# Kernel tuning notes

Measured on AMD Instinct MI355X. Metric: run time of the kernel, lower is better.

## Reference

```python
import math
import jax, jax.numpy as jnp
from jax import lax
import numpy as np

D_MODEL = 1024
BATCH = 8
SEQ = 2048
DEPTH = 2
DEC_BATCH = 128
DEC_SEQ = 8
PAST_LEN = 16384

MIX_W = D_MODEL // 2
N_BRANCH = 4
RET_HEADS = 4
RET_DK = MIX_W // RET_HEADS
RET_DV = MIX_W // RET_HEADS
RET_CHUNK = 64
ROPE_BASE = 10000.0
SSD_HEADDIM = 64
SSD_HEADS = MIX_W // SSD_HEADDIM
SSD_GROUPS = 2
SSD_HPG = SSD_HEADS // SSD_GROUPS
SSD_STATE = 128
SSD_CONV = 4
SSD_CHUNK = 64
SSD_CONV_DIM = MIX_W + 2 * SSD_GROUPS * SSD_STATE
HG_HEADS = 4
HG_DK = MIX_W // HG_HEADS
HG_DV = MIX_W // HG_HEADS
HG_CHUNK = 64
S5_GROUP = 16
S5_GROUPS = MIX_W // S5_GROUP
S5_STATE = 64
D_FF = 4 * D_MODEL
GATE_COLS = N_BRANCH * D_MODEL
IN_COLS = 4 * MIX_W + (MIX_W + SSD_CONV_DIM + SSD_HEADS) + 4 * MIX_W + MIX_W + GATE_COLS
EPS = 1e-6


def _rmsnorm(x, g):
    xf = x.astype(jnp.float32)
    y = xf * lax.rsqrt(jnp.mean(xf * xf, axis=-1, keepdims=True) + EPS)
    return (y * g.astype(jnp.float32)).astype(x.dtype)


def _head_groupnorm(o, g):
    mu = jnp.mean(o, axis=-1, keepdims=True)
    var = jnp.mean(jnp.square(o - mu), axis=-1, keepdims=True)
    return (o - mu) * lax.rsqrt(var + EPS) * g.astype(jnp.float32)


def _chunk_len(L, c):
    return c if L % c == 0 else L


def _to_chunks(a, c):
    B, L = a.shape[:2]
    return jnp.moveaxis(a.reshape((B, L // c, c) + a.shape[2:]), 1, 0)


def _from_chunks(a):
    a = jnp.moveaxis(a, 0, 1)
    return a.reshape((a.shape[0], a.shape[1] * a.shape[2]) + a.shape[3:])


def _masked_exp(mask, seg):
    return jnp.where(mask, jnp.exp(jnp.where(mask, seg, 0.0)), 0.0)


def _rope(x, pos):
    half = x.shape[-1] // 2
    inv = ROPE_BASE ** (-jnp.arange(half, dtype=jnp.float32) / half)
    ang = pos.astype(jnp.float32)[:, None] * inv[None, :]
    cos = jnp.cos(ang)[None, :, None, :]
    sin = jnp.sin(ang)[None, :, None, :]
    x1, x2 = x[..., :half], x[..., half:]
    return jnp.concatenate([x1 * cos - x2 * sin, x1 * sin + x2 * cos], axis=-1)


def _retention(q, k, v, pos, s0):
    L = q.shape[1]
    c = _chunk_len(L, RET_CHUNK)
    q = _rope(q, pos)
    k = _rope(k, pos) * (RET_DK ** -0.5)
    log_g = jnp.log(1.0 - 2.0 ** (-5.0 - jnp.arange(RET_HEADS, dtype=jnp.float32)))
    idx = jnp.arange(c, dtype=jnp.float32)
    diff = idx[:, None] - idx[None, :]
    dmat = jnp.where(diff >= 0, jnp.exp(log_g[:, None, None] * jnp.maximum(diff, 0.0)), 0.0)
    q_dec = jnp.exp(log_g[None, :] * (idx[:, None] + 1.0))
    k_dec = jnp.exp(log_g[None, :] * (c - 1.0 - idx[:, None]))
    chunk_dec = jnp.exp(log_g * c)

    def step(S, blk):
        qc, kc, vc = blk
        att = jnp.einsum('bihd,bjhd->bhij', qc, kc) * dmat
        o = jnp.einsum('bhij,bjhe->bihe', att, vc)
        o = o + jnp.einsum('bihd,bhde->bihe', qc * q_dec[None, :, :, None], S)
        S = S * chunk_dec[None, :, None, None] + jnp.einsum('bjhd,bjhe->bhde', kc * k_dec[None, :, :, None], vc)
        return S, o

    S, o = lax.scan(step, s0, (_to_chunks(q, c), _to_chunks(k, c), _to_chunks(v, c)))
    return _from_chunks(o), S


def _causal_conv(xbc, buf, w, b):
    L = xbc.shape[1]
    full = jnp.concatenate([buf, xbc], axis=1)
    w = w.astype(jnp.float32)
    out = b.astype(jnp.float32) + full[:, 0:L] * w[0]
    for j in range(1, SSD_CONV):
        out = out + full[:, j:j + L] * w[j]
    return jax.nn.silu(out), full[:, -(SSD_CONV - 1):]


def _ssd(x, dt_raw, bm, cm, s0, a_log, dt_bias, d_skip):
    L = x.shape[1]
    c = _chunk_len(L, SSD_CHUNK)
    A = -jnp.exp(a_log.astype(jnp.float32))
    dt = jax.nn.softplus(dt_raw + dt_bias.astype(jnp.float32))
    dA = dt * A
    xdt = x * dt[..., None]
    mask = jnp.tril(jnp.ones((c, c), dtype=bool))

    def step(S, blk):
        xdtc, dAc, bc, cc = blk
        cum = jnp.cumsum(dAc, axis=1)
        cum_t = jnp.moveaxis(cum, 1, -1)
        seg = cum_t[..., :, None] - cum_t[..., None, :]
        lmat = _masked_exp(mask, seg)
        cb = jnp.einsum('bign,bjgn->bgij', cc, bc)
        y = jnp.einsum('bgrij,bjgrp->bigrp', cb[:, :, None] * lmat, xdtc)
        y = y + jnp.einsum('bign,bgrpn->bigrp', cc, S) * jnp.exp(cum)[..., None]
        decay_end = jnp.exp(cum[:, -1:] - cum)
        S = S * jnp.exp(cum[:, -1])[..., None, None] + jnp.einsum('bjgn,bjgrp->bgrpn', bc, xdtc * decay_end[..., None])
        return S, y

    S, y = lax.scan(step, s0, tuple(_to_chunks(a, c) for a in (xdt, dA, bm, cm)))
    y = _from_chunks(y) + x * d_skip.astype(jnp.float32)[..., None]
    return y, S


def _hgrn2(q, f_logit, i, lb, s0):
    L = q.shape[1]
    c = _chunk_len(L, HG_CHUNK)
    q = jax.nn.silu(q)
    f = lb + (1.0 - lb) * jax.nn.sigmoid(f_logit)
    log_f = jnp.log(f)
    k = (1.0 - lb) * jax.nn.sigmoid(-f_logit)
    mask = jnp.tril(jnp.ones((c, c), dtype=bool))[:, :, None, None]

    def step(S, blk):
        qc, kc, ic, lfc = blk
        G = jnp.cumsum(lfc, axis=1)
        seg = G[:, :, None] - G[:, None, :]
        dec = _masked_exp(mask, seg)
        att = jnp.einsum('bijhd,bjhd->bhij', qc[:, :, None] * dec, kc)
        o = jnp.einsum('bhij,bjhe->bihe', att, ic)
        o = o + jnp.einsum('bihd,bhde->bihe', qc * jnp.exp(G), S)
        g_last = G[:, -1]
        S = S * jnp.exp(g_last)[..., None] + jnp.einsum('bjhd,bjhe->bhde', kc * jnp.exp(g_last[:, None] - G), ic)
        return S, o

    S, o = lax.scan(step, s0, tuple(_to_chunks(a, c) for a in (q, k, i, log_f)))
    return _from_chunks(o), S


def _cmul(ar, ai, br, bi):
    return ar * br - ai * bi, ar * bi + ai * br


def _s5_combine(e1, e2):
    a1r, a1i, b1r, b1i = e1
    a2r, a2i, b2r, b2i = e2
    ar, ai = _cmul(a2r, a2i, a1r, a1i)
    br, bi = _cmul(a2r, a2i, b1r, b1i)
    return ar, ai, br + b2r, bi + b2i


def _s5(u, h0_re, h0_im, a_re, a_im, b_re, b_im, c_re, c_im, d, log_dt, w_glu):
    B, L = u.shape[:2]
    a_re, a_im, b_re, b_im, c_re, c_im, d, log_dt = (t.astype(jnp.float32) for t in (a_re, a_im, b_re, b_im, c_re, c_im, d, log_dt))
    dt = jnp.exp(log_dt)[:, None]
    mag = jnp.exp(dt * a_re)
    ab_re, ab_im = mag * jnp.cos(dt * a_im), mag * jnp.sin(dt * a_im)
    den = a_re * a_re + a_im * a_im
    n_re, n_im = ab_re - 1.0, ab_im
    f_re = (n_re * a_re + n_im * a_im) / den
    f_im = (n_im * a_re - n_re * a_im) / den
    bb_re = f_re[..., None] * b_re - f_im[..., None] * b_im
    bb_im = f_re[..., None] * b_im + f_im[..., None] * b_re
    bu_re = jnp.einsum('blgm,gpm->blgp', u, bb_re)
    bu_im = jnp.einsum('blgm,gpm->blgp', u, bb_im)
    i_re, i_im = _cmul(ab_re, ab_im, h0_re, h0_im)
    bu_re = bu_re.at[:, 0].add(i_re)
    bu_im = bu_im.at[:, 0].add(i_im)
    a_re_t = jnp.broadcast_to(ab_re, bu_re.shape)
    a_im_t = jnp.broadcast_to(ab_im, bu_im.shape)
    _, _, h_re, h_im = lax.associative_scan(_s5_combine, (a_re_t, a_im_t, bu_re, bu_im), axis=1)
    y = jnp.einsum('gmp,blgp->blgm', c_re, h_re) - jnp.einsum('gmp,blgp->blgm', c_im, h_im) + d * u
    z = jax.nn.gelu(y.reshape(B, L, MIX_W))
    out = z * jax.nn.sigmoid(jnp.matmul(z, w_glu.astype(jnp.float32)))
    return out, h_re[:, -1], h_im[:, -1]


def _layer(x, st, p, lb, pos):
    B, L, _ = x.shape
    h = _rmsnorm(x, p['g_pre_mix'])
    proj = jnp.matmul(h, p['w_in']).astype(jnp.float32)
    sizes = (MIX_W,) * 4 + (MIX_W, SSD_CONV_DIM, SSD_HEADS) + (MIX_W,) * 4 + (MIX_W, GATE_COLS)
    (rq, rk, rv, rg, sz, sxbc, sdt, hq, hf, hi, hg, su, gl) = jnp.split(proj, np.cumsum(sizes)[:-1].tolist(), axis=-1)

    def heads(a, n):
        return a.reshape(B, L, n, a.shape[-1] // n)

    o_ret, s_ret = _retention(heads(rq, RET_HEADS), heads(rk, RET_HEADS), heads(rv, RET_HEADS), pos, st['ret'])
    o_ret = _head_groupnorm(o_ret, p['ret_gn']).reshape(B, L, MIX_W) * jax.nn.silu(rg)

    xbc, conv_new = _causal_conv(sxbc, st['conv'], p['ssd_conv_w'], p['ssd_conv_b'])
    xs, bm, cm = jnp.split(xbc, [MIX_W, MIX_W + SSD_GROUPS * SSD_STATE], axis=-1)
    grp = (SSD_GROUPS, SSD_HPG)
    y, s_ssd = _ssd(xs.reshape(B, L, SSD_GROUPS, SSD_HPG, SSD_HEADDIM), sdt.reshape(B, L, SSD_GROUPS, SSD_HPG),
                    bm.reshape(B, L, SSD_GROUPS, SSD_STATE), cm.reshape(B, L, SSD_GROUPS, SSD_STATE),
                    st['ssd'].reshape(B, SSD_GROUPS, SSD_HPG, SSD_HEADDIM, SSD_STATE),
                    p['ssd_a_log'].reshape(grp), p['ssd_dt_bias'].reshape(grp), p['ssd_d'].reshape(grp))
    y = y.reshape(B, L, MIX_W) * jax.nn.silu(sz)
    o_ssd = _rmsnorm(y.reshape(B, L, SSD_GROUPS, MIX_W // SSD_GROUPS), p['ssd_norm'].reshape(SSD_GROUPS, MIX_W // SSD_GROUPS)).reshape(B, L, MIX_W)
    s_ssd = s_ssd.reshape(B, SSD_HEADS, SSD_HEADDIM, SSD_STATE)

    o_hg, s_hg = _hgrn2(heads(hq, HG_HEADS), heads(hf, HG_HEADS), heads(hi, HG_HEADS), lb.reshape(HG_HEADS, HG_DK), st['hgrn'])
    o_hg = _rmsnorm(o_hg, p['hg_norm']).reshape(B, L, MIX_W) * jax.nn.sigmoid(hg)

# ... rest of the reference not shown
```

## Files before the change

### kernel.hip

```cpp
#include <hip/hip_runtime.h>
#include <hip/hip_cooperative_groups.h>
#include <cstdio>
#include <cstdint>
namespace cg = cooperative_groups;

#ifndef SINGLE_LAUNCH
#define SINGLE_LAUNCH 1
#endif
#ifndef ONLY
#define ONLY -1
#endif
#define EN(k) (ONLY < 0 || ONLY == (k))

typedef unsigned short u16;
using bf16x8 = __attribute__((ext_vector_type(8))) short;
using bf16x4 = __attribute__((ext_vector_type(4))) short;
using f32x4  = __attribute__((ext_vector_type(4))) float;
typedef unsigned u32x4 __attribute__((ext_vector_type(4)));
#define DI __device__ __forceinline__
#define MFMA16(a, b, c) __builtin_amdgcn_mfma_f32_16x16x32_bf16((a), (b), (c), 0, 0, 0)

constexpr int MTOK = 17408;
constexpr int MPR  = 16384;
constexpr int DM   = 1024;
constexpr int NP   = 6272;
constexpr int NIN  = 10368;
constexpr int DFF  = 4096;
constexpr int INC  = 10248;
constexpr int C_RQ = 0, C_RK = 512, C_RV = 1024, C_RG = 1536, C_SZ = 2048, C_SXBC = 2560;
constexpr int C_HQ = 3584, C_HF = 4096, C_HI = 4608, C_HG = 5120, C_SU = 5632, C_SDT = 6144;
constexpr float EPS = 1e-6f;
constexpr int HLD = 1024, WLD1 = 1024, ULD = 4096, WLD4 = 4096, OLD = 2048, ZLD = 512, WLD5 = 512;
constexpr int NITEMS = 160 + 128 * 20;
constexpr int NPHASE = 21;

struct Params {
  const float* in[35];
  float* out;
  u16 *wt_in, *wt_ff1, *wt_ff2, *wt_br, *wt_out, *wt_glu;
  u16 *hb, *pbuf, *obuf, *zs5;
  float* tbuf;
  unsigned* counters;
  unsigned* bar;
  float* ssq;
  u16* slocal;
  float* segdec;
  float* hlocal;
  int nseg, cps;
  size_t o_ret_p, o_ret_s, o_ssd_p, o_ssd_s, o_conv_p, o_conv_s, o_hg_p, o_hg_s, o_s5r_p, o_s5r_s, o_s5i_p, o_s5i_s;
};

DI int tidq() { int t = threadIdx.x; asm volatile("" : "+v"(t)); return t; }
typedef __bf16 bf16v2 __attribute__((ext_vector_type(2)));
typedef float f32v2 __attribute__((ext_vector_type(2)));
DI unsigned pack2(float a, float b) { f32v2 v = {a, b}; return __builtin_bit_cast(unsigned, __builtin_convertvector(v, bf16v2)); }
DI u16 f2bf(float f) { return (u16)(pack2(f, 0.f) & 0xffffu); }
DI float bf2f(u16 h) { return __uint_as_float(((unsigned)h) << 16); }
DI float sigmoidf_(float x) { return 1.f / (1.f + __expf(-x)); }
DI float siluf_(float x) { return x / (1.f + __expf(-x)); }
DI float softplusf_(float x) { return x > 20.f ? x : log1pf(__expf(x)); }
DI float gelu_tanh(float x) {
  float u = 0.7978845608028654f * (x + 0.044715f * x * x * x);
  float e = __expf(2.f * u);
  float th = 1.f - 2.f / (e + 1.f);
  return 0.5f * x * (1.f + th);
}
DI float wave_sum(float v) {
#pragma unroll
  for (int m = 32; m >= 1; m >>= 1) v += __shfl_xor(v, m);
  return v;
}
DI float sum16(float v) {
#pragma unroll
  for (int m = 8; m >= 1; m >>= 1) v += __shfl_xor(v, m);
  return v;
}
DI void sincos_red(float a, float& s, float& c) {
  float n = rintf(a * 0.15915494309189535f);
  float r = fmaf(-n, 6.28125f, a);
  r = fmaf(-n, 1.9353071795864769e-3f, r);
  s = __sinf(r); c = __cosf(r);
}

DI int map_win(int my) {
  if (my < 3584) return my;
  if (my < 6144) return my + 8;
  if (my < 6152) return my - 6144 + 3584;
  if (my < 6272) return -1;
  return my - 120;
}
DI void transpose_tile(const float* __restrict__ src, int src_ld, u16* __restrict__ dst, int dst_ld,
                       int k0, int n0, int mapmode, char* smem) {
  float* tile = (float*)smem;
  const int tid = tidq();
  {
    const int n = tid & 63;
    int sc = n0 + n;
    if (mapmode) sc = map_win(sc);
#pragma unroll
    for (int i = 0; i < 16; ++i) {
      int k = (tid >> 6) + 4 * i;
      float v = (sc >= 0) ? src[(size_t)(k0 + k) * src_ld + sc] : 0.f;
      tile[n * 65 + k] = v;
    }
  }
  __syncthreads();
  {
    const int n = tid >> 2, kc = (tid & 3) * 16;
    unsigned pk[8];
#pragma unroll
    for (int x = 0; x < 8; ++x) pk[x] = pack2(tile[n * 65 + kc + 2 * x], tile[n * 65 + kc + 2 * x + 1]);
    uint4* d = (uint4*)(dst + (size_t)(n0 + n) * dst_ld + k0 + kc);
    d[0] = make_uint4(pk[0], pk[1], pk[2], pk[3]);
    d[1] = make_uint4(pk[4], pk[5], pk[6], pk[7]);
  }
  __syncthreads();
}

__device__ void phase_convert(const Params& p, char* smem) {
  constexpr int PER = 5472;
  for (int t = blockIdx.x; t < 2 * PER; t += gridDim.x) {
    int l = t / PER, r = t % PER;
    if (r < 2592) {
      int nt = r / 16, kt = r % 16;
      transpose_tile(p.in[12] + (size_t)l * DM * INC, INC, p.wt_in + (size_t)l * NIN * WLD1, WLD1, kt * 64, nt * 64, 1, smem);
    } else if (r < 3616) {
      r -= 2592; int nt = r / 16, kt = r % 16;
      transpose_tile(p.in[33] + (size_t)l * DM * DFF, DFF, p.wt_ff1 + (size_t)l * DFF * WLD1, WLD1, kt * 64, nt * 64, 0, smem);
    } else if (r < 4640) {
      r -= 3616; int nt = r / 64, kt = r % 64;
      transpose_tile(p.in[34] + (size_t)l * DFF * DM, DM, p.wt_ff2 + (size_t)l * DM * WLD4, WLD4, kt * 64, nt * 64, 0, smem);
    } else if (r < 4896) {
      r -= 4640; int nt = r / 16, kt = r % 16;
      transpose_tile(p.in[32] + (size_t)l * DM * DM, DM, p.wt_out + (size_t)l * DM * WLD1, WLD1, kt * 64, nt * 64, 0, smem);
    } else if (r < 5408) {
      r -= 4896; int b = r / 128; r %= 128; int nt = r / 8, kt = r % 8;
      transpose_tile(p.in[31] + (size_t)(l * 4 + b) * 512 * DM, DM, p.wt_br + (size_t)(l * 4 + b) * DM * WLD5, WLD5, kt * 64, nt * 64, 0, smem);
    } else {
      r -= 5408; int nt = r / 8, kt = r % 8;
      transpose_tile(p.in[30] + (size_t)l * 512 * 512, 512, p.wt_glu + (size_t)l * 512 * WLD5, WLD5, kt * 64, nt * 64, 0, smem);
    }
  }
}

__device__ void phase_rownorm(const Params& p, bool from_input, const float* __restrict__ t, const float* __restrict__ gpost,
                              const float* __restrict__ gpre, u16* __restrict__ hout) {
  const int lane = tidq() & 63, w = tidq() >> 6;
  float* xbuf = p.out;
  for (int row = blockIdx.x * 4 + w; row < MTOK; row += gridDim.x * 4) {
    const float* xin = from_input ? (row < MPR ? p.in[0] + (size_t)row * DM : p.in[1] + (size_t)(row - MPR) * DM)
                                  : xbuf + (size_t)row * DM;
    float4 x[4];
#pragma unroll
    for (int k = 0; k < 4; ++k) x[k] = *(const float4*)(xin + lane * 4 + 256 * k);
    if (t) {
      float4 tv[4];
      float ss = 0.f;
#pragma unroll
      for (int k = 0; k < 4; ++k) {
        tv[k] = *(const float4*)(t + (size_t)row * DM + lane * 4 + 256 * k);
        ss += tv[k].x * tv[k].x + tv[k].y * tv[k].y + tv[k].z * tv[k].z + tv[k].w * tv[k].w;
      }
      ss = wave_sum(ss);
      float r = rsqrtf(ss * (1.f / DM) + EPS);
#pragma unroll
      for (int k = 0; k < 4; ++k) {
        float4 g = *(const float4*)(gpost + lane * 4 + 256 * k);
        x[k].x += tv[k].x * r * g.x; x[k].y += tv[k].y * r * g.y; x[k].z += tv[k].z * r * g.z; x[k].w += tv[k].w * r * g.w;
      }
    }
#pragma unroll
    for (int k = 0; k < 4; ++k) *(float4*)(xbuf + (size_t)row * DM + lane * 4 + 256 * k) = x[k];
    if (hout) {
      float ss = 0.f;
#pragma unroll
      for (int k = 0; k < 4; ++k) ss += x[k].x * x[k].x + x[k].y * x[k].y + x[k].z * x[k].z + x[k].w * x[k].w;
      ss = wave_sum(ss);
      float r = rsqrtf(ss * (1.f / DM) + EPS);
#pragma unroll
      for (int k = 0; k < 4; ++k) {
        float4 g = *(const float4*)(gpre + lane * 4 + 256 * k);
        uint2 o;
        o.x = pack2(x[k].x * r * g.x, x[k].y * r * g.y);
        o.y = pack2(x[k].z * r * g.z, x[k].w * r * g.w);
        *(uint2*)(hout + (size_t)row * HLD + lane * 4 + 256 * k) = o;
      }
    }
  }
}

DI int swz(int r, int c) { return r * 128 + ((c ^ ((r >> 1) & 7)) << 4); }

#define GEMM_COMPUTE(AS_) do { const char* as_ = (AS_); const char* bs_ = as_ + 16384; \
  _Pragma("unroll") for (int s_ = 0; s_ < 2; ++s_) { \
    bf16x8 af_[4], bfr_[4]; \
    _Pragma("unroll") for (int i_ = 0; i_ < 4; ++i_) af_[i_] = *(const bf16x8*)(as_ + swz(wm * 64 + i_ * 16 + r16, s_ * 4 + quad)); \
    _Pragma("unroll") for (int j_ = 0; j_ < 4; ++j_) bfr_[j_] = *(const bf16x8*)(bs_ + swz(wn * 64 + j_ * 16 + r16, s_ * 4 + quad)); \
    _Pragma("unroll") for (int i_ = 0; i_ < 4; ++i_) \
      _Pragma("unroll") for (int j_ = 0; j_ < 4; ++j_) acc[i_][j_] = MFMA16(bfr_[j_], af_[i_], acc[i_][j_]); \
  } } while (0)

struct Stage { u32x4 a0, a1, a2, a3, b0, b1, b2, b3; };
DI void gload(Stage& s, const u16* ag, const u16* bg, int lda, int ldb, int kt) {
  s.a0 = *(const u32x4*)(ag + (size_t)0 * 32 * lda + kt * 64);
  s.a1 = *(const u32x4*)(ag + (size_t)1 * 32 * lda + kt * 64);
  s.a2 = *(const u32x4*)(ag + (size_t)2 * 32 * lda + kt * 64);
  s.a3 = *(const u32x4*)(ag + (size_t)3 * 32 * lda + kt * 64);
  s.b0 = *(const u32x4*)(bg + (size_t)0 * 32 * ldb + kt * 64);
  s.b1 = *(const u32x4*)(bg + (size_t)1 * 32 * ldb + kt * 64);
  s.b2 = *(const u32x4*)(bg + (size_t)2 * 32 * ldb + kt * 64);
  s.b3 = *(const u32x4*)(bg + (size_t)3 * 32 * ldb + kt * 64);
}
DI void lwrite(const Stage& s, char* d, int lr, int lc) {
  *(u32x4*)(d + swz(lr, lc)) = s.a0;
  *(u32x4*)(d + swz(lr + 32, lc)) = s.a1;
  *(u32x4*)(d + swz(lr + 64, lc)) = s.a2;
  *(u32x4*)(d + swz(lr + 96, lc)) = s.a3;
  *(u32x4*)(d + 16384 + swz(lr, lc)) = s.b0;
  *(u32x4*)(d + 16384 + swz(lr + 32, lc)) = s.b1;
  *(u32x4*)(d + 16384 + swz(lr + 64, lc)) = s.b2;
  *(u32x4*)(d + 16384 + swz(lr + 96, lc)) = s.b3;
}

template <bool DEEP>
DI void gemm_kloop(f32x4 (&acc)[4][4], const u16* __restrict__ A, int lda, const u16* __restrict__ Bt, int ldb,
                   int K, int m0, int n0, char* smem) {
  const int tid = tidq(), lane = tid & 63, w = tid >> 6, wm = w >> 1, wn = w & 1, r16 = lane & 15, quad = lane >> 4;
  const int lr = tid >> 3, lc = tid & 7;
  const u16* ag = A + (size_t)(m0 + lr) * lda + lc * 8;
  const u16* bg = Bt + (size_t)(n0 + lr) * ldb + lc * 8;
  const int nk = K >> 6;
  Stage s0;
  gload(s0, ag, bg, lda, ldb, 0);
  if (DEEP) {
    Stage s1;
    gload(s1, ag, bg, lda, ldb, 1);
    lwrite(s0, smem, lr, lc);
    __syncthreads();
    for (int kt = 0; kt < nk; kt += 2) {
      if (kt + 2 < nk) gload(s0, ag, bg, lda, ldb, kt + 2);
      GEMM_COMPUTE(smem);
      lwrite(s1, smem + 32768, lr, lc);
      __syncthreads();
      if (kt + 3 < nk) gload(s1, ag, bg, lda, ldb, kt + 3);
      GEMM_COMPUTE(smem + 32768);
      if (kt + 2 < nk) lwrite(s0, smem, lr, lc);
      __syncthreads();
    }
  } else {
    lwrite(s0, smem, lr, lc);
    __syncthreads();
    for (int kt = 0; kt < nk; ++kt) {
      const bool more = (kt + 1 < nk);
      if (more) gload(s0, ag, bg, lda, ldb, kt + 1);
      GEMM_COMPUTE(smem + (kt & 1) * 32768);
      if (more) lwrite(s0, smem + ((kt + 1) & 1) * 32768, lr, lc);
      __syncthreads();
    }
  }
}

DI void zero_acc(f32x4 (&acc)[4][4]) {
#pragma unroll
  for (int i = 0; i < 4; ++i)
#pragma unroll
    for (int j = 0; j < 4; ++j) acc[i][j] = f32x4{0.f, 0.f, 0.f, 0.f};
}

enum { EPI_BF16 = 0, EPI_SIG = 1, EPI_RELU2 = 2, EPI_F32 = 3, EPI_GLU = 4 };

template <int EPI>
DI void gemm_epilogue(f32x4 (&acc)[4][4], int m0, int n0, void* outp, int ldc, const u16* aux, int ldaux) {
  const int lane = tidq() & 63, w = tidq() >> 6, wm = w >> 1, wn = w & 1, r16 = lane & 15, quad = lane >> 4;
#pragma unroll
  for (int i = 0; i < 4; ++i) {
    const int m = m0 + wm * 64 + i * 16 + r16;
#pragma unroll
    for (int j = 0; j < 4; ++j) {
      const int n = n0 + wn * 64 + j * 16 + quad * 4;
      f32x4 v = acc[i][j];
      if (EPI == EPI_F32) {
        *(float4*)((float*)outp + (size_t)m * ldc + n) = make_float4(v[0], v[1], v[2], v[3]);
      } else {
        if (EPI == EPI_SIG) {
#pragma unroll
          for (int x = 0; x < 4; ++x) v[x] = sigmoidf_(v[x]);
        } else if (EPI == EPI_RELU2) {
#pragma unroll
          for (int x = 0; x < 4; ++x) { float r = fmaxf(v[x], 0.f); v[x] = r * r; }
        } else if (EPI == EPI_GLU) {
          uint2 zz = *(const uint2*)(aux + (size_t)m * ldaux + n);
          v[0] = bf2f((u16)(zz.x & 0xffff)) * sigmoidf_(v[0]);
          v[1] = bf2f((u16)(zz.x >> 16)) * sigmoidf_(v[1]);
// ... 84 lines not shown
    for (int j = 0; j < 4; ++j) {
      const int n = n0 + wn * 64 + j * 16 + quad * 4;
      uint2 o; o.x = pack2(macc[i][j][0], macc[i][j][1]); o.y = pack2(macc[i][j][2], macc[i][j][3]);
      *(uint2*)(p.hb + (size_t)m * HLD + n) = o;
    }
  }
}

constexpr int QS = 136;
constexpr int TS = 20;
constexpr int OFS = 260;

template <int MODE>
__device__ void run_chain(const Params& p, int l, int seq, int sub, int seg, int pass, char* smem) {
  constexpr int NE = 2;
  const int tid = tidq(), lane = tid & 63, w = tid >> 6, r16 = lane & 15, quad = lane >> 4;
  const bool prompt = seq < 8;
  const int bidx = prompt ? seq : seq - 8;
  const int NB = prompt ? 8 : 128;
  const int L = prompt ? 2048 : 8;
  const int row0 = prompt ? seq * 2048 : MPR + (seq - 8) * 8;
  const int pos0 = prompt ? 0 : 16384;
  const int cps = p.cps;
  const int ch_begin = prompt ? seg * cps : 0;
  const int ch_end = prompt ? ch_begin + cps : 1;
  const bool light = prompt && (pass == 1);
  const bool last_seg = !prompt || (seg == p.nseg - 1);
  const int cid = seq * 12 + MODE * 4 + sub;

  u16* Qa = (u16*)smem;
  u16* Ka = (u16*)(smem + 4352);
  u16* KuT = (u16*)(smem + 8704);
  u16* VaT = (u16*)(smem + 13824);
  u16* VuT = (MODE == 1) ? (u16*)(smem + 24064) : VaT;
  float* Of = (float*)(smem + 34304);
  u16* Raw = (u16*)(smem + 34304);
  u16* Xc = (u16*)(smem + 50944);
  float* tot = (float*)(smem + 55040);
  float* cdec = (float*)(smem + 59136);
  float* dtl = (float*)(smem + 59392);
  float* rsc = (float*)(smem + 59648);
  float* clast = (float*)(smem + 60160);
  float* segacc = (float*)(smem + 60176);

  const float* sin_ = nullptr;
  float* sout = nullptr;
  if (MODE == 0) {
    if (!prompt) sin_ = p.in[2] + (((size_t)l * 128 + bidx) * 4 + sub) * 16384;
    sout = p.out + (prompt ? p.o_ret_p : p.o_ret_s) + (((size_t)l * NB + bidx) * 4 + sub) * 16384;
  } else if (MODE == 2) {
    if (!prompt) sin_ = p.in[5] + (((size_t)l * 128 + bidx) * 4 + sub) * 16384;
    sout = p.out + (prompt ? p.o_hg_p : p.o_hg_s) + (((size_t)l * NB + bidx) * 4 + sub) * 16384;
  } else {
    if (!prompt) sin_ = p.in[3] + (((size_t)l * 128 + bidx) * 8 + sub * 2 + (w >> 1)) * 8192;
    sout = p.out + (prompt ? p.o_ssd_p : p.o_ssd_s) + (((size_t)l * NB + bidx) * 8 + sub * 2 + (w >> 1)) * 8192;
  }

  float lg = 0.f;
  if (MODE == 0) lg = log1pf(-exp2f(-5.f - (float)sub));

  int sbase = (MODE == 1) ? (((w & 1) * 32 + r16) * 128 + quad * 4) : (quad * 512 + w * 32 + r16);
  asm volatile("" : "+v"(sbase));
  f32x4 S[8][NE];
#pragma unroll
  for (int t = 0; t < 8; ++t)
#pragma unroll
    for (int u = 0; u < NE; ++u) {
      if (sin_) {
        if (MODE == 1) {
          S[t][u] = *(const f32x4*)(sin_ + sbase + u * 2048 + t * 16);
        } else {
#pragma unroll
          for (int jj = 0; jj < 4; ++jj) S[t][u][jj] = sin_[sbase + t * 2048 + jj * 128 + u * 16];
        }
      } else {
        S[t][u] = f32x4{0.f, 0.f, 0.f, 0.f};
      }
    }
  if (prompt && pass == 2) {
    for (int r = 0; r < seg; ++r) {
      const uint2* sl = (const uint2*)(p.slocal + (size_t)(cid * (p.nseg - 1) + r) * 16384) + tid;
      const float* sd = p.segdec + (size_t)(cid * 7 + r) * 128;
      float dsc = 1.f;
      if (MODE == 0) dsc = __expf(lg * (float)(16 * cps));
      if (MODE == 1) dsc = __expf(sd[w >> 1]);
#pragma unroll
      for (int t = 0; t < 8; ++t) {
        f32x4 dv = f32x4{dsc, dsc, dsc, dsc};
        if (MODE == 2) {
          f32x4 lv = *(const f32x4*)(sd + t * 16 + quad * 4);
          dv = f32x4{__expf(lv[0]), __expf(lv[1]), __expf(lv[2]), __expf(lv[3])};
        }
#pragma unroll
        for (int u = 0; u < NE; ++u) {
          uint2 pk = sl[(t * NE + u) * 256];
          S[t][u][0] = S[t][u][0] * dv[0] + bf2f((u16)(pk.x & 0xffff));
          S[t][u][1] = S[t][u][1] * dv[1] + bf2f((u16)(pk.x >> 16));
          S[t][u][2] = S[t][u][2] * dv[2] + bf2f((u16)(pk.y & 0xffff));
          S[t][u][3] = S[t][u][3] * dv[3] + bf2f((u16)(pk.y >> 16));
        }
      }
    }
  }

  float lbv = 0.f;
  float hg_tot = 0.f;
  float cprev[2][3];
  float cw[2][4], cb[2];
  int ccidx[2];
  float dt_bias = 0.f, dt_A = 0.f;
  float rinv = 0.f, rcD = 1.f, rsD = 0.f;
  const int gg = sub >> 1, pair = sub & 1;
  if (MODE == 0) {
    rinv = exp2f(-(float)(tid & 63) * (13.287712379549449f / 64.f));
    rsD = __sinf(rinv); rcD = __cosf(rinv);
  }
  if (MODE == 2) {
    if (l == 1) {
      float a0 = p.in[20][sub * 128 + (tid & 127)], a1 = p.in[20][512 + sub * 128 + (tid & 127)];
      float mx = fmaxf(a0, a1);
      float e0 = __expf(a0 - mx), e1 = __expf(a1 - mx);
      lbv = e1 / (e0 + e1);
    }
  }
  if (MODE == 1) {
    if (tid < 32) {
      const int hh = sub * 2 + (tid >> 4);
      dt_A = -__expf(p.in[16][l * 8 + hh]);
      dt_bias = p.in[17][l * 8 + hh];
    }
    if (tid < 2) segacc[tid] = 0.f;
#pragma unroll
    for (int k = 0; k < 2; ++k) {
      int ci = tid + 256 * k;
      int cc = 0;
      if (ci < 128) cc = gg * 256 + pair * 128 + ci;
      else if (ci < 256) cc = 512 + gg * 128 + (ci - 128);
      else cc = 768 + gg * 128 + (ci - 256);
      if (ci >= 384) cc = 0;
      ccidx[k] = cc;
#pragma unroll
      for (int j = 0; j < 4; ++j) cw[k][j] = p.in[14][((size_t)l * 4 + j) * 1024 + cc];
      cb[k] = p.in[15][l * 1024 + cc];
#pragma unroll
      for (int j = 0; j < 3; ++j) {
        float v = 0.f;
        if (!prompt) v = p.in[4][(((size_t)l * 128 + bidx) * 3 + j) * 1024 + cc];
        else if (ch_begin > 0) v = bf2f(p.pbuf[(size_t)(row0 + ch_begin * 16 - 3 + j) * NP + C_SXBC + cc]);
        cprev[k][j] = v;
      }
    }
  }

  const int lt = tid >> 4, lc = tid & 15;
  uint4 r0, r1, r2, g0;
  unsigned rdt = 0;
  const uint4 z4 = make_uint4(0, 0, 0, 0);
  r0 = r1 = r2 = g0 = z4;
  auto load_raw = [&](int ch) {
    const int t0 = ch * 16;
    const int nv = (L - t0 < 16) ? (L - t0) : 16;
    const u16* Pr = p.pbuf + (size_t)(row0 + t0 + lt) * NP;
    r0 = r1 = r2 = g0 = z4;
    rdt = 0;
    if (lt < nv) {
      if (MODE == 0) {
        r0 = *(const uint4*)(Pr + C_RQ + sub * 128 + lc * 8);
        r1 = *(const uint4*)(Pr + C_RK + sub * 128 + lc * 8);
        r2 = *(const uint4*)(Pr + C_RV + sub * 128 + lc * 8);
        g0 = *(const uint4*)(Pr + C_RG + sub * 128 + lc * 8);
      } else if (MODE == 2) {
        r0 = *(const uint4*)(Pr + C_HQ + sub * 128 + lc * 8);
        r1 = *(const uint4*)(Pr + C_HF + sub * 128 + lc * 8);
        r2 = *(const uint4*)(Pr + C_HI + sub * 128 + lc * 8);
        g0 = *(const uint4*)(Pr + C_HG + sub * 128 + lc * 8);
      } else {
        r0 = *(const uint4*)(Pr + C_SXBC + gg * 256 + pair * 128 + lc * 8);
        r1 = *(const uint4*)(Pr + C_SXBC + 512 + gg * 128 + lc * 8);
        r2 = *(const uint4*)(Pr + C_SXBC + 768 + gg * 128 + lc * 8);
        g0 = *(const uint4*)(Pr + C_SZ + gg * 256 + pair * 128 + lc * 8);
        if (lc < 2) rdt = Pr[C_SDT + sub * 2 + lc];
      }
    }
  };
  load_raw(ch_begin);

  for (int ch = ch_begin; ch < ch_end; ++ch) {
    const int t0 = ch * 16;
    const int nvalid = (L - t0 < 16) ? (L - t0) : 16;
    float sscale = 1.f;
    int tidv = threadIdx.x;
    asm volatile("" : "+v"(tidv));
    const int tid = tidv, lane = tid & 63, w = tid >> 6, r16 = lane & 15, quad = lane >> 4, lt = tid >> 4, lc = tid & 15;

    *(uint4*)(Raw + lt * 128 + lc * 8) = r0;
    *(uint4*)(Raw + 2048 + lt * 128 + lc * 8) = r1;
    *(uint4*)(Raw + 4096 + lt * 128 + lc * 8) = r2;
    if (MODE == 1) { if (lc < 2) Raw[6144 + lt * 2 + lc] = (u16)rdt; }
    const uint4 gc0 = g0;
    __syncthreads();
    if (ch + 1 < ch_end) load_raw(ch + 1);

    if (MODE == 0) {
      const int which = tid >> 7, pr = tid & 63, th = (tid >> 6) & 1;
      if (which == 1 || !light) {
        const u16* R = Raw + which * 2048;
        float sn, cs;
        sincos_red((float)(pos0 + t0 + th * 8) * rinv, sn, cs);
#pragma unroll
        for (int x = 0; x < 8; ++x) {
          const int t = th * 8 + x;
          float x1 = bf2f(R[t * 128 + pr]);
          float x2 = bf2f(R[t * 128 + pr + 64]);
          float y1 = x1 * cs - x2 * sn, y2 = x1 * sn + x2 * cs;
          if (which) {
            y1 *= 0.08838834764831845f; y2 *= 0.08838834764831845f;
            Ka[t * QS + pr] = f2bf(y1); Ka[t * QS + pr + 64] = f2bf(y2);
            float kd = __expf(lg * (float)(nvalid - 1 - t));
            KuT[pr * TS + t] = f2bf(y1 * kd);
            KuT[(pr + 64) * TS + t] = f2bf(y2 * kd);
          } else {
            Qa[t * QS + pr] = f2bf(y1); Qa[t * QS + pr + 64] = f2bf(y2);
          }
          float ncs = cs * rcD - sn * rsD;
          sn = sn * rcD + cs * rsD; cs = ncs;
        }
      }
      if (tid < 16) cdec[tid] = lg * (float)(tid + 1);
      sscale = __expf(lg * (float)nvalid);
    } else if (MODE == 2) {
      const int d = tid & 127, th = tid >> 7;
      float cl[8], kk[8], qv[8];
      float c = 0.f;
#pragma unroll
      for (int x = 0; x < 8; ++x) {
        const int t = th * 8 + x;
        kk[x] = 0.f; qv[x] = 0.f;
        if (t < nvalid) {
          float z = bf2f(Raw[2048 + t * 128 + d]);
          float sg = sigmoidf_(z);
          float f = lbv + (1.f - lbv) * sg;
          c += __logf(f);
          kk[x] = (1.f - lbv) * (1.f - sg);
          if (!light) qv[x] = siluf_(bf2f(Raw[t * 128 + d]));
        }
        cl[x] = c;
      }
      tot[th * 128 + d] = c;
      __syncthreads();
      const float c_lo = tot[d];
      const float c_all = c_lo + tot[128 + d];
      const float off = th ? c_lo : 0.f;
#pragma unroll
      for (int x = 0; x < 8; ++x) {
        const int t = th * 8 + x;
        const float ct = off + cl[x];
        if (!light) {
          Qa[t * QS + d] = f2bf(qv[x] * __expf(ct));
          Ka[t * QS + d] = f2bf(kk[x] * __expf(-ct));
        }
        KuT[d * TS + t] = f2bf(kk[x] * __expf(c_all - ct));
      }
      if (th == 0) { rsc[d] = __expf(c_all); hg_tot += c_all; }
    } else {
      if (tid < 32) {
        const int hl = tid >> 4, t = tid & 15;
        float dtv = 0.f, c = 0.f;
        if (t < nvalid) {
          dtv = softplusf_(bf2f(Raw[6144 + t * 2 + hl]) + dt_bias);
          c = dtv * dt_A;
        }
#pragma unroll
        for (int o = 1; o < 16; o <<= 1) {
          float v = __shfl_up(c, o, 16);
          if (t >= o) c += v;
        }
        cdec[hl * 16 + t] = c;
        dtl[hl * 16 + t] = dtv;
        if (t == 15) { clast[hl] = c; segacc[hl] += c; }
      }
      __syncthreads();
#pragma unroll
      for (int k = 0; k < 2; ++k) {
        const int ci = tid + 256 * k;
        if (ci < 256 || (ci < 384 && !light)) {
          const int hl = (ci < 128) ? (ci >> 6) : 0;
          const float cl = clast[hl];
          const u16* R = Raw + ((ci < 128) ? ci : ((ci < 256) ? (2048 + (ci - 128)) : (4096 + (ci - 256))));
#pragma unroll 4
          for (int t = 0; t < 16; ++t) {
            float v = 0.f;
            if (t < nvalid) {
              float raw = bf2f(R[t * 128]);
              float o = cb[k] + cprev[k][0] * cw[k][0] + cprev[k][1] * cw[k][1] + cprev[k][2] * cw[k][2] + raw * cw[k][3];
              cprev[k][0] = cprev[k][1]; cprev[k][1] = cprev[k][2]; cprev[k][2] = raw;
              v = siluf_(o);
            }
            if (ci < 128) {
              float dtv = dtl[hl * 16 + t];
              if (!light) { Xc[t * 128 + ci] = f2bf(v); VaT[ci * TS + t] = f2bf(v * dtv); }
              VuT[ci * TS + t] = f2bf(v * dtv * __expf(cl - cdec[hl * 16 + t]));
            } else if (ci < 256) {
              u16 a = f2bf(v);
              if (!light) Ka[t * QS + (ci - 128)] = a;
              KuT[(ci - 128) * TS + t] = a;
            } else {
              Qa[t * QS + (ci - 256)] = f2bf(v);
            }
          }
        }
      }
    }
    if (MODE != 1) {
      const int e = tid & 127, th = tid >> 7;
#pragma unroll
      for (int x = 0; x < 4; ++x) {
        const int t = th * 8 + 2 * x;
        unsigned lo = Raw[4096 + t * 128 + e], hi = Raw[4096 + (t + 1) * 128 + e];
        *(unsigned*)(VaT + e * TS + t) = lo | (hi << 16);
      }
    }
    __syncthreads();

    {
      const float* cd = cdec + ((MODE == 1) ? (w >> 1) * 16 : 0);
      bf16x8 attA;
      float rr[4];
      bf16x8 qf[4];
      if (!light) {
        f32x4 at = f32x4{0.f, 0.f, 0.f, 0.f};
#pragma unroll
        for (int s = 0; s < 4; ++s) {
          bf16x8 a = *(const bf16x8*)(Ka + r16 * QS + s * 32 + quad * 8);
          bf16x8 b = *(const bf16x8*)(Qa + r16 * QS + s * 32 + quad * 8);
          at = MFMA16(a, b, at);
        }
        float ci_ = (MODE != 2) ? cd[r16] : 0.f;
        float vv[4];
#pragma unroll
        for (int jj = 0; jj < 4; ++jj) {
          int j = quad * 4 + jj;
          float v = at[jj];
          if (MODE != 2) v *= __expf(fminf(ci_ - cd[j], 0.f));
          vv[jj] = (j <= r16) ? v : 0.f;
        }
        unsigned a01 = pack2(vv[0], vv[1]), a23 = pack2(vv[2], vv[3]);
        attA = __builtin_bit_cast(bf16x8, (u32x4){a01, a23, 0u, 0u});
#pragma unroll
        for (int jj = 0; jj < 4; ++jj) rr[jj] = (MODE != 2) ? __expf(cd[quad * 4 + jj]) : 1.f;
#pragma unroll
        for (int s = 0; s < 4; ++s) {
          bf16x4 lo = *(const bf16x4*)(Qa + r16 * QS + s * 32 + quad * 4);
          bf16x4 hi = *(const bf16x4*)(Qa + r16 * QS + s * 32 + 16 + quad * 4);
          qf[s] = bf16x8{lo[0], lo[1], lo[2], lo[3], hi[0], hi[1], hi[2], hi[3]};
        }
      }
      __syncthreads();
      if (!light) {
#pragma unroll
        for (int u = 0; u < NE; ++u) {
          const int e0 = (w * NE + u) * 16;
          bf16x4 v4 = *(const bf16x4*)(VaT + (e0 + r16) * TS + quad * 4);
          bf16x8 vb = bf16x8{v4[0], v4[1], v4[2], v4[3], 0, 0, 0, 0};
          f32x4 o1 = MFMA16(attA, vb, (f32x4{0.f, 0.f, 0.f, 0.f}));
          f32x4 o2 = f32x4{0.f, 0.f, 0.f, 0.f};
#pragma unroll
          for (int s = 0; s < 4; ++s) {
            u32x4 sp = {pack2(S[2 * s][u][0], S[2 * s][u][1]), pack2(S[2 * s][u][2], S[2 * s][u][3]),
                        pack2(S[2 * s + 1][u][0], S[2 * s + 1][u][1]), pack2(S[2 * s + 1][u][2], S[2 * s + 1][u][3])};
            o2 = MFMA16(qf[s], __builtin_bit_cast(bf16x8, sp), o2);
          }
#pragma unroll
          for (int jj = 0; jj < 4; ++jj) Of[(quad * 4 + jj) * OFS + e0 + r16] = o1[jj] + rr[jj] * o2[jj];
        }
      }
      float hs = 1.f;
      if (MODE == 0) hs = sscale;
      if (MODE == 1) hs = __expf(clast[w >> 1]);
#pragma unroll
      for (int u = 0; u < NE; ++u) {
        const int e0 = (w * NE + u) * 16;
        bf16x4 v4 = *(const bf16x4*)(VuT + (e0 + r16) * TS + quad * 4);
        bf16x8 vb = bf16x8{v4[0], v4[1], v4[2], v4[3], 0, 0, 0, 0};
#pragma unroll
        for (int t = 0; t < 8; ++t) {
          bf16x4 k4 = *(const bf16x4*)(KuT + (t * 16 + r16) * TS + quad * 4);
          bf16x8 ka = bf16x8{k4[0], k4[1], k4[2], k4[3], 0, 0, 0, 0};
          f32x4 sv = S[t][u];
          if (MODE == 2) {
            f32x4 r4 = *(const f32x4*)(rsc + t * 16 + quad * 4);
            sv[0] *= r4[0]; sv[1] *= r4[1]; sv[2] *= r4[2]; sv[3] *= r4[3];
          } else {
            sv[0] *= hs; sv[1] *= hs; sv[2] *= hs; sv[3] *= hs;
          }
          S[t][u] = MFMA16(ka, vb, sv);
        }
      }
    }
    __syncthreads();

    if (!light) {
      const int i = tid >> 4, eg = tid & 15;
      const int grow = row0 + t0 + i;
      unsigned gw[4] = {gc0.x, gc0.y, gc0.z, gc0.w};
      if (MODE == 0 || MODE == 2) {
        float o[8];
#pragma unroll
        for (int x = 0; x < 8; ++x) o[x] = Of[i * OFS + eg * 8 + x];
        float s1 = 0.f;
        float mu = 0.f;
        if (MODE == 0) {
#pragma unroll
          for (int x = 0; x < 8; ++x) s1 += o[x];
          mu = sum16(s1) * (1.f / 128.f);
        }
        float s2 = 0.f;
#pragma unroll
        for (int x = 0; x < 8; ++x) { o[x] -= mu; s2 += o[x] * o[x]; }
        float r = rsqrtf(sum16(s2) * (1.f / 128.f) + EPS);
        if (i < nvalid) {
          const float* gain = (MODE == 0) ? (p.in[13] + (l * 4 + sub) * 128 + eg * 8) : (p.in[21] + l * 128 + eg * 8);
          float res[8];
#pragma unroll
          for (int x = 0; x < 8; ++x) {
            float g = bf2f((u16)((x & 1) ? (gw[x >> 1] >> 16) : (gw[x >> 1] & 0xffff)));
            float gate = (MODE == 0) ? siluf_(g) : sigmoidf_(g);
            res[x] = o[x] * r * gain[x] * gate;
          }
          uint4 ov = make_uint4(pack2(res[0], res[1]), pack2(res[2], res[3]), pack2(res[4], res[5]), pack2(res[6], res[7]));
          const int ocol = ((MODE == 0) ? 0 : 1024) + sub * 128 + eg * 8;
          *(uint4*)(p.obuf + (size_t)grow * OLD + ocol) = ov;
        }
      } else {
        float y[8];
        const int chb = eg * 8;
        const float Dh = p.in[18][l * 8 + sub * 2 + (chb >> 6)];
        float s2 = 0.f;
#pragma unroll
        for (int x = 0; x < 8; ++x) {
          float g = bf2f((u16)((x & 1) ? (gw[x >> 1] >> 16) : (gw[x >> 1] & 0xffff)));
          float v = Of[i * OFS + chb + x] + bf2f(Xc[i * 128 + chb + x]) * Dh;
          v *= siluf_(g);
          y[x] = v; s2 += v * v;
        }
        s2 = sum16(s2);
        if (i < nvalid) {
          if (eg == 0) p.ssq[(size_t)grow * 4 + sub] = s2;
          uint4 ov = make_uint4(pack2(y[0], y[1]), pack2(y[2], y[3]), pack2(y[4], y[5]), pack2(y[6], y[7]));
          *(uint4*)(p.obuf + (size_t)grow * OLD + 512 + sub * 128 + chb) = ov;
        }
      }
    }
    __syncthreads();
  }

  if (light) {
    uint2* sl = (uint2*)(p.slocal + (size_t)(cid * (p.nseg - 1) + seg) * 16384) + tid;
#pragma unroll
    for (int t = 0; t < 8; ++t)
#pragma unroll
      for (int u = 0; u < NE; ++u)
        sl[(t * NE + u) * 256] = make_uint2(pack2(S[t][u][0], S[t][u][1]), pack2(S[t][u][2], S[t][u][3]));
    float* sd = p.segdec + (size_t)(cid * 7 + seg) * 128;
    if (MODE == 1) { if (tid < 2) sd[tid] = segacc[tid]; }
    if (MODE == 2) { if (tid < 128) sd[tid] = hg_tot; }
  } else if (last_seg) {
    asm volatile("" : "+v"(sbase));
#pragma unroll
    for (int t = 0; t < 8; ++t)
#pragma unroll
      for (int u = 0; u < NE; ++u) {
        if (MODE == 1) {
          *(f32x4*)(sout + sbase + u * 2048 + t * 16) = S[t][u];
        } else {
#pragma unroll
          for (int jj = 0; jj < 4; ++jj) sout[sbase + t * 2048 + jj * 128 + u * 16] = S[t][u][jj];
        }
      }
    if (MODE == 1) {
      float* co = p.out + (prompt ? p.o_conv_p : p.o_conv_s) + ((size_t)l * NB + bidx) * 3 * 1024;
#pragma unroll
      for (int k = 0; k < 2; ++k) {
        const int ci = tid + 256 * k;
        if (ci < 128 || (ci < 384 && pair == 0)) {
#pragma unroll
          for (int j = 0; j < 3; ++j) co[j * 1024 + ccidx[k]] = cprev[k][j];
        }
      }
    }
  }
}

__device__ void run_s5(const Params& p, int l, int seq, int gq, int seg, int pass, char* smem) {
  const int tid = tidq(), lane = tid & 63, w = tid >> 6, r16 = lane & 15, quad = lane >> 4;
  const int g = gq * 4 + w;
  const bool prompt = seq < 8;
  const int bidx = prompt ? seq : seq - 8;
  const int NB = prompt ? 8 : 128;
  const int row0 = prompt ? seq * 2048 : MPR + (seq - 8) * 8;
  const int nch = prompt ? p.cps : 1;
  const int ch_begin = prompt ? seg * nch : 0;
  const int ch_end = ch_begin + nch;
  const int nvalid = prompt ? 16 : 8;
  const bool light = prompt && (pass == 1);
  const bool last_seg = !prompt || (seg == p.nseg - 1);
  char* wb = smem + w * 5120;
  u16* Hs = (u16*)wb;
  u16* Us = (u16*)(wb + 4352);
  const int lg_ = l * 32 + g;

  const float dt = __expf(p.in[29][lg_]);
  float Ar[4][4], Ai[4][4];
  float fre[4], fim[4];
  float dtare[4], thv[4];
#pragma unroll
  for (int i = 0; i < 4; ++i) {
    const int pi = i * 16 + r16;
    const float are = p.in[22][lg_ * 64 + pi], aim = p.in[23][lg_ * 64 + pi];
    const float th = dt * aim;
    float sn, cs; sincos_red(th, sn, cs);
    float shalf, chalf; sincos_red(0.5f * th, shalf, chalf);
    const float em1 = expm1f(dt * are);
    const float mag = em1 + 1.f;
    const float abr = mag * cs, abi = mag * sn;
    const float nre = em1 * cs - 2.f * shalf * shalf, nim = abi;
    const float den = are * are + aim * aim;
    fre[i] = (nre * are + nim * aim) / den; fim[i] = (nim * are - nre * aim) / den;
    dtare[i] = dt * are; thv[i] = th;
    Ar[0][i] = abr; Ai[0][i] = abi;
    Ar[1][i] = abr * abr - abi * abi; Ai[1][i] = 2.f * abr * abi;
    Ar[2][i] = Ar[1][i] * abr - Ai[1][i] * abi; Ai[2][i] = Ar[1][i] * abi + Ai[1][i] * abr;
    Ar[3][i] = Ar[1][i] * Ar[1][i] - Ai[1][i] * Ai[1][i]; Ai[3][i] = 2.f * Ar[1][i] * Ai[1][i];
  }
  bf16x8 Bop[8];
#pragma unroll
  for (int nt = 0; nt < 8; ++nt) {
    const int i = nt & 3;
    u32x4 pk = {0u, 0u, 0u, 0u};
    if (quad < 2) {
      const size_t bo = ((size_t)lg_ * 64 + i * 16 + r16) * 16 + quad * 8;
      const float4 br0 = *(const float4*)(p.in[24] + bo), br1 = *(const float4*)(p.in[24] + bo + 4);
      const float4 bi0 = *(const float4*)(p.in[25] + bo), bi1 = *(const float4*)(p.in[25] + bo + 4);
      const float brv[8] = {br0.x, br0.y, br0.z, br0.w, br1.x, br1.y, br1.z, br1.w};
      const float biv[8] = {bi0.x, bi0.y, bi0.z, bi0.w, bi1.x, bi1.y, bi1.z, bi1.w};
      float v[8];
#pragma unroll
      for (int j = 0; j < 8; ++j)
        v[j] = (nt < 4) ? (fre[i] * brv[j] - fim[i] * biv[j]) : (fre[i] * biv[j] + fim[i] * brv[j]);
      pk = u32x4{pack2(v[0], v[1]), pack2(v[2], v[3]), pack2(v[4], v[5]), pack2(v[6], v[7])};
    }
    Bop[nt] = __builtin_bit_cast(bf16x8, pk);
  }
  bf16x8 Cop[4];
  float Dm[4] = {0.f, 0.f, 0.f, 0.f};
  if (!light) {
#pragma unroll
    for (int s = 0; s < 4; ++s) {
      const int n0 = 32 * s + quad * 8;
      const float* src = ((n0 >= 64) ? p.in[27] : p.in[26]) + ((size_t)lg_ * 16 + r16) * 64 + (n0 & 63);
      const float sg = (n0 >= 64) ? -1.f : 1.f;
      const float4 c0 = *(const float4*)src, c1 = *(const float4*)(src + 4);
      Cop[s] = __builtin_bit_cast(bf16x8, (u32x4{pack2(sg * c0.x, sg * c0.y), pack2(sg * c0.z, sg * c0.w),
                                                 pack2(sg * c1.x, sg * c1.y), pack2(sg * c1.z, sg * c1.w)}));
    }
#pragma unroll
    for (int jj = 0; jj < 4; ++jj) Dm[jj] = p.in[28][lg_ * 16 + quad * 4 + jj];
  }
  float hr[4], hi[4];
#pragma unroll
  for (int i = 0; i < 4; ++i) { hr[i] = 0.f; hi[i] = 0.f; }
  if (!prompt) {
#pragma unroll
    for (int i = 0; i < 4; ++i) {
      hr[i] = p.in[6][((size_t)(l * 128 + bidx) * 32 + g) * 64 + i * 16 + r16];
      hi[i] = p.in[7][((size_t)(l * 128 + bidx) * 32 + g) * 64 + i * 16 + r16];
    }
  } else if (pass == 2 && seg > 0) {
    const float len = (float)(nch * 16);
#pragma unroll
    for (int i = 0; i < 4; ++i) {
      const float pm = __expf(len * dtare[i]);
      float ps, pc; sincos_red(len * thv[i], ps, pc);
      const float pr_ = pm * pc, pi_ = pm * ps;
      for (int r = 0; r < seg; ++r) {
        const float* hl = p.hlocal + ((size_t)((seq * 32 + g) * 7 + r)) * 128;
        const float lr_ = hl[i * 16 + r16], li_ = hl[64 + i * 16 + r16];
        const float nr = pr_ * hr[i] - pi_ * hi[i] + lr_;
        const float ni = pr_ * hi[i] + pi_ * hr[i] + li_;
        hr[i] = nr; hi[i] = ni;
// ... 366 lines not shown
```

Measured before the change: 3.985 ms.

## Widen weight transpose tiles, hoist norm gains, share exponentials in HGRN prep

The weight-conversion transpose now handles 128-deep K tiles per block. It issues 32 independent loads per thread before writing to shared memory, which halves the tile count and raises memory-level parallelism. Per-channel norm gains and the SSD D skip are loaded once into registers before the chunk loop instead of being re-read from global memory for every row. The HGRN chunk prep computes one exp(-ct) per position and derives the other factors from it with a reciprocal and a product with exp(c_all). This replaces three exponentials with one, but it can change rounding and overflow behaviour.

```diff
diff --git a/kernel.hip b/kernel.hip
--- a/kernel.hip
+++ b/kernel.hip
@@ -97,48 +97,50 @@
     const int n = tid & 63;
     int sc = n0 + n;
     if (mapmode) sc = map_win(sc);
-#pragma unroll
-    for (int i = 0; i < 16; ++i) {
-      int k = (tid >> 6) + 4 * i;
-      float v = (sc >= 0) ? src[(size_t)(k0 + k) * src_ld + sc] : 0.f;
-      tile[n * 65 + k] = v;
-    }
+    const float* sp = src + (size_t)(k0 + (tid >> 6)) * src_ld + (sc >= 0 ? sc : 0);
+    float v[32];
+#pragma unroll
+    for (int i = 0; i < 32; ++i) v[i] = sp[(size_t)(4 * i) * src_ld];
+#pragma unroll
+    for (int i = 0; i < 32; ++i) tile[n * 129 + (tid >> 6) + 4 * i] = (sc >= 0) ? v[i] : 0.f;
   }
   __syncthreads();
   {
-    const int n = tid >> 2, kc = (tid & 3) * 16;
-    unsigned pk[8];
-#pragma unroll
-    for (int x = 0; x < 8; ++x) pk[x] = pack2(tile[n * 65 + kc + 2 * x], tile[n * 65 + kc + 2 * x + 1]);
+    const int n = tid >> 2, kc = (tid & 3) * 32;
+    unsigned pk[16];
+#pragma unroll
+    for (int x = 0; x < 16; ++x) pk[x] = pack2(tile[n * 129 + kc + 2 * x], tile[n * 129 + kc + 2 * x + 1]);
     uint4* d = (uint4*)(dst + (size_t)(n0 + n) * dst_ld + k0 + kc);
     d[0] = make_uint4(pk[0], pk[1], pk[2], pk[3]);
     d[1] = make_uint4(pk[4], pk[5], pk[6], pk[7]);
+    d[2] = make_uint4(pk[8], pk[9], pk[10], pk[11]);
+    d[3] = make_uint4(pk[12], pk[13], pk[14], pk[15]);
   }
   __syncthreads();
 }
 
 __device__ void phase_convert(const Params& p, char* smem) {
-  constexpr int PER = 5472;
+  constexpr int PER = 2736;
   for (int t = blockIdx.x; t < 2 * PER; t += gridDim.x) {
     int l = t / PER, r = t % PER;
-    if (r < 2592) {
-      int nt = r / 16, kt = r % 16;
-      transpose_tile(p.in[12] + (size_t)l * DM * INC, INC, p.wt_in + (size_t)l * NIN * WLD1, WLD1, kt * 64, nt * 64, 1, smem);
-    } else if (r < 3616) {
-      r -= 2592; int nt = r / 16, kt = r % 16;
-      transpose_tile(p.in[33] + (size_t)l * DM * DFF, DFF, p.wt_ff1 + (size_t)l * DFF * WLD1, WLD1, kt * 64, nt * 64, 0, smem);
-    } else if (r < 4640) {
-      r -= 3616; int nt = r / 64, kt = r % 64;
-      transpose_tile(p.in[34] + (size_t)l * DFF * DM, DM, p.wt_ff2 + (size_t)l * DM * WLD4, WLD4, kt * 64, nt * 64, 0, smem);
-    } else if (r < 4896) {
-      r -= 4640; int nt = r / 16, kt = r % 16;
-      transpose_tile(p.in[32] + (size_t)l * DM * DM, DM, p.wt_out + (size_t)l * DM * WLD1, WLD1, kt * 64, nt * 64, 0, smem);
-    } else if (r < 5408) {
-      r -= 4896; int b = r / 128; r %= 128; int nt = r / 8, kt = r % 8;
-      transpose_tile(p.in[31] + (size_t)(l * 4 + b) * 512 * DM, DM, p.wt_br + (size_t)(l * 4 + b) * DM * WLD5, WLD5, kt * 64, nt * 64, 0, smem);
+    if (r < 1296) {
+      int nt = r / 8, kt = r % 8;
+      transpose_tile(p.in[12] + (size_t)l * DM * INC, INC, p.wt_in + (size_t)l * NIN * WLD1, WLD1, kt * 128, nt * 64, 1, smem);
+    } else if (r < 1808) {
+      r -= 1296; int nt = r / 8, kt = r % 8;
+      transpose_tile(p.in[33] + (size_t)l * DM * DFF, DFF, p.wt_ff1 + (size_t)l * DFF * WLD1, WLD1, kt * 128, nt * 64, 0, smem);
+    } else if (r < 2320) {
+      r -= 1808; int nt = r / 32, kt = r % 32;
+      transpose_tile(p.in[34] + (size_t)l * DFF * DM, DM, p.wt_ff2 + (size_t)l * DM * WLD4, WLD4, kt * 128, nt * 64, 0, smem);
+    } else if (r < 2448) {
+      r -= 2320; int nt = r / 8, kt = r % 8;
+      transpose_tile(p.in[32] + (size_t)l * DM * DM, DM, p.wt_out + (size_t)l * DM * WLD1, WLD1, kt * 128, nt * 64, 0, smem);
+    } else if (r < 2704) {
+      r -= 2448; int b = r / 64; r %= 64; int nt = r / 4, kt = r % 4;
+      transpose_tile(p.in[31] + (size_t)(l * 4 + b) * 512 * DM, DM, p.wt_br + (size_t)(l * 4 + b) * DM * WLD5, WLD5, kt * 128, nt * 64, 0, smem);
     } else {
-      r -= 5408; int nt = r / 8, kt = r % 8;
-      transpose_tile(p.in[30] + (size_t)l * 512 * 512, 512, p.wt_glu + (size_t)l * 512 * WLD5, WLD5, kt * 64, nt * 64, 0, smem);
+      r -= 2704; int nt = r / 4, kt = r % 4;
+      transpose_tile(p.in[30] + (size_t)l * 512 * 512, 512, p.wt_glu + (size_t)l * 512 * WLD5, WLD5, kt * 128, nt * 64, 0, smem);
     }
   }
 }
@@ -529,6 +531,16 @@
     }
   }
 
+  float fgain[8];
+  {
+    const int eg_ = tid & 15;
+#pragma unroll
+    for (int x = 0; x < 8; ++x) {
+      if (MODE == 0) fgain[x] = p.in[13][(l * 4 + sub) * 128 + eg_ * 8 + x];
+      else if (MODE == 2) fgain[x] = p.in[21][l * 128 + eg_ * 8 + x];
+      else fgain[x] = p.in[18][l * 8 + sub * 2 + ((eg_ * 8) >> 6)];
+    }
+  }
   const int lt = tid >> 4, lc = tid & 15;
   uint4 r0, r1, r2, g0;
   unsigned rdt = 0;
@@ -628,17 +640,19 @@
       const float c_lo = tot[d];
       const float c_all = c_lo + tot[128 + d];
       const float off = th ? c_lo : 0.f;
+      const float e_all = __expf(c_all);
 #pragma unroll
       for (int x = 0; x < 8; ++x) {
         const int t = th * 8 + x;
         const float ct = off + cl[x];
+        const float ein = __expf(-ct);
         if (!light) {
-          Qa[t * QS + d] = f2bf(qv[x] * __expf(ct));
-          Ka[t * QS + d] = f2bf(kk[x] * __expf(-ct));
-        }
-        KuT[d * TS + t] = f2bf(kk[x] * __expf(c_all - ct));
-      }
-      if (th == 0) { rsc[d] = __expf(c_all); hg_tot += c_all; }
+          Qa[t * QS + d] = f2bf(qv[x] * __frcp_rn(ein));
+          Ka[t * QS + d] = f2bf(kk[x] * ein);
+        }
+        KuT[d * TS + t] = f2bf(kk[x] * ein * e_all);
+      }
+      if (th == 0) { rsc[d] = e_all; hg_tot += c_all; }
     } else {
       if (tid < 32) {
         const int hl = tid >> 4, t = tid & 15;
@@ -796,13 +810,12 @@
         for (int x = 0; x < 8; ++x) { o[x] -= mu; s2 += o[x] * o[x]; }
         float r = rsqrtf(sum16(s2) * (1.f / 128.f) + EPS);
         if (i < nvalid) {
-          const float* gain = (MODE == 0) ? (p.in[13] + (l * 4 + sub) * 128 + eg * 8) : (p.in[21] + l * 128 + eg * 8);
           float res[8];
 #pragma unroll
           for (int x = 0; x < 8; ++x) {
             float g = bf2f((u16)((x & 1) ? (gw[x >> 1] >> 16) : (gw[x >> 1] & 0xffff)));
             float gate = (MODE == 0) ? siluf_(g) : sigmoidf_(g);
-            res[x] = o[x] * r * gain[x] * gate;
+            res[x] = o[x] * r * fgain[x] * gate;
           }
           uint4 ov = make_uint4(pack2(res[0], res[1]), pack2(res[2], res[3]), pack2(res[4], res[5]), pack2(res[6], res[7]));
           const int ocol = ((MODE == 0) ? 0 : 1024) + sub * 128 + eg * 8;
@@ -811,7 +824,7 @@
       } else {
         float y[8];
         const int chb = eg * 8;
-        const float Dh = p.in[18][l * 8 + sub * 2 + (chb >> 6)];
+        const float Dh = fgain[0];
         float s2 = 0.f;
 #pragma unroll
         for (int x = 0; x < 8; ++x) {
```

Result: no change. 3.917 ms (-1.7%).
